# Performance work log

Hardware: AMD Instinct MI355X
Metric: run time of the kernel (lower is better)

Reference implementation:

```python
"""One layer of a hybrid post-norm (DeepNorm) decoder trunk.

Inputs:  x   (BATCH, SEQ, D_MODEL) float32 residual-stream input
         mem (BATCH, 256, D_MODEL) float32 memory tokens
         per-layer parameters stacked on a leading DEPTH axis; one T5 relative
         position bias table (32 buckets x 16 self-attention heads) shared by all layers.
Output:  (BATCH, SEQ, D_MODEL)

Per layer:
  h = x W_in + b_in, columns partitioned into two parallel head groups:
    A: sliding-window (128) GQA with learned per-head sinks (8 q heads, 2 kv heads)
    B: DSA sparse attention: lightning indexer -> top-k keys -> gathered MLA
       latent attention in MQA (absorbed) form (8 heads, latent rank 128)
  both self-attention groups add the shared T5 relative-position bias.
  x = LN(alpha*x + concat(A, B) W_o)
  x = LN(alpha*x + CrossAttn(x, mem))          4 heads over 256 memory tokens
  x = LN(alpha*x + relu(x W_up)^2 W_down)      squared-ReLU MLP
"""
import math
import jax, jax.numpy as jnp
from jax import lax
import numpy as np

D_MODEL = 1024
BATCH = 8
SEQ = 4096
DEPTH = 1

HEAD_DIM = 64
SWA_HEADS = 8
SWA_KV_HEADS = 2
SWA_WINDOW = 128
DSA_HEADS = 8
DSA_KV_RANK = 128
IDX_HEADS = 8
IDX_DIM = 64
IDX_TOPK_MAX = 256
DSA_QBLOCK = 128
REL_BUCKETS = 32
REL_MAX_DIST = 128
N_SELF_HEADS = SWA_HEADS + DSA_HEADS
MEM_LEN = 256
MEM_HEADS = 4
MEM_HEAD_DIM = D_MODEL // MEM_HEADS
D_FF = 4 * D_MODEL
DN_ALPHA = (2.0 * DEPTH) ** 0.25
DN_BETA = (8.0 * DEPTH) ** -0.25
LN_EPS = 1e-5
NEG_INF = -1e30
IN_SPLITS = (SWA_HEADS * HEAD_DIM,
             SWA_KV_HEADS * HEAD_DIM,
             SWA_KV_HEADS * HEAD_DIM,
             DSA_HEADS * HEAD_DIM,
             DSA_KV_RANK,
             IDX_HEADS * IDX_DIM,
             IDX_DIM,
             IDX_HEADS)
D_IN = sum(IN_SPLITS)
MIX_WIDTH = (SWA_HEADS + DSA_HEADS) * HEAD_DIM


def layer_norm(x, g, b):
    xf = x.astype(jnp.float32)
    mu = jnp.mean(xf, axis=-1, keepdims=True)
    var = jnp.mean(jnp.square(xf - mu), axis=-1, keepdims=True)
    return ((xf - mu) * lax.rsqrt(var + LN_EPS) * g.astype(jnp.float32) + b.astype(jnp.float32)).astype(x.dtype)


def rms_norm(x, g):
    xf = x.astype(jnp.float32)
    ms = jnp.mean(jnp.square(xf), axis=-1, keepdims=True)
    return (xf * lax.rsqrt(ms + LN_EPS) * g.astype(jnp.float32)).astype(x.dtype)


def rel_bucket(dist):
    """T5 unidirectional bucket of causal distance t - s (int32, clamped at 0)."""
    n = jnp.maximum(dist, 0)
    max_exact = REL_BUCKETS // 2
    nf = jnp.maximum(n, 1).astype(jnp.float32)
    large = max_exact + (jnp.log(nf / max_exact) / math.log(REL_MAX_DIST / max_exact)
                         * (REL_BUCKETS - max_exact)).astype(jnp.int32)
    large = jnp.minimum(large, REL_BUCKETS - 1)
    return jnp.where(n < max_exact, n, large)


def swa_sink_attention(q, k, v, sinks, rel_table):
    """q (B,T,Hq,dh); k,v (B,T,Hkv,dh); sinks (Hq,); rel_table (32,Hq). Banded blocks of width W."""
    B, T, Hq, dh = q.shape
    W = SWA_WINDOW
    nb = T // W
    Hkv = SWA_KV_HEADS
    G = Hq // Hkv
    qb = q.reshape(B, nb, W, Hkv, G, dh)

    def band_blocks(z):
        zp = jnp.pad(z, ((0, 0), (W, 0), (0, 0), (0, 0)))
        prev = zp[:, :T].reshape(B, nb, W, Hkv, dh)
        cur = z.reshape(B, nb, W, Hkv, dh)
        return jnp.concatenate([prev, cur], axis=2)

    kb = band_blocks(k)
    vb = band_blocks(v)
    s = jnp.einsum('bnqkgd,bnskd->bnkgqs', qb, kb,
                   preferred_element_type=jnp.float32) * (dh ** -0.5)
    qi = jnp.arange(W)[:, None]
    si = jnp.arange(2 * W)[None, :]
    rel = qi + W - si
    band = (rel >= 0) & (rel < W)
    has_prev = (jnp.arange(nb) > 0)[:, None, None] | (si >= W)[None]
    valid = band[None] & has_prev
    bias = rel_table[rel_bucket(rel)].astype(jnp.float32)
    bias = jnp.transpose(bias, (2, 0, 1)).reshape(Hkv, G, W, 2 * W)
    logits = jnp.where(valid[None, :, None, None, :, :], s + bias, NEG_INF)
    sink = sinks.astype(jnp.float32).reshape(Hkv, G)[:, :, None, None]
    m = jnp.maximum(jnp.max(logits, axis=-1, keepdims=True), sink)
    p = jnp.exp(logits - m)
    denom = jnp.sum(p, axis=-1, keepdims=True) + jnp.exp(sink - m)
    o = jnp.einsum('bnkgqs,bnskd->bnqkgd', (p / denom).astype(v.dtype), vb)
    return o.reshape(B, T, Hq * dh)


def dsa_attention(q, c_kv, iq, ik, iw, w_uk, w_uv, rel_table):
    """DSA: indexer top-k selection, then MLA attention (absorbed MQA form) over gathered latents.
    q (B,T,H,dh); c_kv (B,T,dc); iq (B,T,Hi,di); ik (B,T,di); iw (B,T,Hi);
    w_uk, w_uv (H,dc,dh); rel_table (32,H)."""
    B, T, H, dh = q.shape
    topk = min(IDX_TOPK_MAX, T // 4)
    QB = DSA_QBLOCK
    nb = T // QB
    q_lat = jnp.einsum('bthd,hcd->bthc', q, w_uk) * (dh ** -0.5)
    key_pos = jnp.arange(T)

    def to_blocks(z):
        return jnp.moveaxis(z.reshape(B, nb, QB, *z.shape[2:]), 1, 0)

    def block(args):
        ql, iqb, iwb, n = args
        t = n * QB + jnp.arange(QB)
        dots = jnp.einsum('bqhd,bsd->bqhs', iqb, ik,
                          preferred_element_type=jnp.float32) * (IDX_DIM ** -0.5)
        score = jnp.einsum('bqh,bqhs->bqs', iwb.astype(jnp.float32), jax.nn.relu(dots))
        causal = key_pos[None, :] <= t[:, None]
        score = jnp.where(causal[None], score, NEG_INF)
        _, idx = lax.top_k(score, topk)
        ok = idx <= t[None, :, None]
        sel = jax.vmap(lambda c, i: c[i])(c_kv, idx)
        logits = jnp.einsum('bqhc,bqkc->bhqk', ql, sel, preferred_element_type=jnp.float32)
        bias = rel_table[rel_bucket(t[None, :, None] - idx)].astype(jnp.float32)
        logits = jnp.where(ok[:, None], logits + jnp.moveaxis(bias, 3, 1), NEG_INF)
        p = jax.nn.softmax(logits, axis=-1).astype(sel.dtype)
        o_lat = jnp.einsum('bhqk,bqkc->bqhc', p, sel)
        return jnp.einsum('bqhc,hcd->bqhd', o_lat, w_uv)

    out = lax.map(block, (to_blocks(q_lat), to_blocks(iq), to_blocks(iw), jnp.arange(nb)))
    return jnp.moveaxis(out, 0, 1).reshape(B, T, H * dh)


def memory_cross_attention(x, mem, wq, bq, wkv, bkv, wo, bo):
    B, T, _ = x.shape
    M = mem.shape[1]
    q = (x @ wq + bq).reshape(B, T, MEM_HEADS, MEM_HEAD_DIM)
    kv = mem @ wkv + bkv
    k, v = jnp.split(kv, 2, axis=-1)
    k = k.reshape(B, M, MEM_HEADS, MEM_HEAD_DIM)
    v = v.reshape(B, M, MEM_HEADS, MEM_HEAD_DIM)
    s = jnp.einsum('bthd,bmhd->bhtm', q, k, preferred_element_type=jnp.float32) * (MEM_HEAD_DIM ** -0.5)
    p = jax.nn.softmax(s, axis=-1).astype(v.dtype)
    o = jnp.einsum('bhtm,bmhd->bthd', p, v).reshape(B, T, D_MODEL)
    return o @ wo + bo


def setup_inputs(seed: int = 0) -> dict:
    key = jax.random.key(seed)
    ks = jax.random.split(key, 40)
    f32 = jnp.float32

    def w(k, shape, fan_in, scale=1.0):
        return jax.random.normal(k, shape, f32) * (fan_in ** -0.5) * scale

    def gain(k, shape):
        return 1.0 + 0.05 * jax.random.normal(k, shape, f32)

    def small(k, shape):
        return 0.01 * jax.random.normal(k, shape, f32)

    L = DEPTH
    return {
        "x": jax.random.normal(ks[0], (BATCH, SEQ, D_MODEL), f32),
        "mem": jax.random.normal(ks[1], (BATCH, MEM_LEN, D_MODEL), f32),
        "ln_emb_g": gain(ks[2], (D_MODEL,)),
        "ln_emb_b": small(ks[3], (D_MODEL,)),
        "w_in": w(ks[4], (L, D_MODEL, D_IN), D_MODEL),
        "b_in": small(ks[5], (L, D_IN)),
        "swa_sinks": 0.5 * jax.random.normal(ks[6], (L, SWA_HEADS), f32),
        "dsa_kv_norm_g": gain(ks[7], (L, DSA_KV_RANK)),
        "dsa_w_uk": w(ks[8], (L, DSA_HEADS, DSA_KV_RANK, HEAD_DIM), DSA_KV_RANK),
        "dsa_w_uv": w(ks[9], (L, DSA_HEADS, DSA_KV_RANK, HEAD_DIM), DSA_KV_RANK),
        "idx_k_ln_g": gain(ks[10], (L, IDX_DIM)),
        "idx_k_ln_b": small(ks[11], (L, IDX_DIM)),
        "rel_bias": 0.5 * jax.random.normal(ks[12], (REL_BUCKETS, N_SELF_HEADS), f32),
        "w_o": w(ks[13], (L, MIX_WIDTH, D_MODEL), MIX_WIDTH, DN_BETA),
        "b_o": small(ks[14], (L, D_MODEL)),
        "ln1_g": gain(ks[15], (L, D_MODEL)),
        "ln1_b": small(ks[16], (L, D_MODEL)),
        "xa_wq": w(ks[17], (L, D_MODEL, D_MODEL), D_MODEL),
        "xa_bq": small(ks[18], (L, D_MODEL)),
        "xa_wkv": w(ks[19], (L, D_MODEL, 2 * D_MODEL), D_MODEL),
        "xa_bkv": small(ks[20], (L, 2 * D_MODEL)),
        "xa_wo": w(ks[21], (L, D_MODEL, D_MODEL), D_MODEL, DN_BETA),
        "xa_bo": small(ks[22], (L, D_MODEL)),
        "ln2_g": gain(ks[23], (L, D_MODEL)),
        "ln2_b": small(ks[24], (L, D_MODEL)),
        "w_up": w(ks[25], (L, D_MODEL, D_FF), D_MODEL),
        "b_up": small(ks[26], (L, D_FF)),
        "w_down": w(ks[27], (L, D_FF, D_MODEL), D_FF, DN_BETA),
        "b_down": small(ks[28], (L, D_MODEL)),
        "ln3_g": gain(ks[29], (L, D_MODEL)),
        "ln3_b": small(ks[30], (L, D_MODEL)),
    }


def reference(x, mem, ln_emb_g, ln_emb_b, w_in, b_in, swa_sinks, dsa_kv_norm_g, dsa_w_uk, dsa_w_uv,
              idx_k_ln_g, idx_k_ln_b, rel_bias, w_o, b_o, ln1_g, ln1_b, xa_wq, xa_bq, xa_wkv, xa_bkv,
              xa_wo, xa_bo, ln2_g, ln2_b, w_up, b_up, w_down, b_down, ln3_g, ln3_b):
    B, T, _ = x.shape
    offsets = [int(o) for o in np.cumsum(IN_SPLITS)[:-1]]
    rel_a = rel_bias[:, :SWA_HEADS]
    rel_b = rel_bias[:, SWA_HEADS:]
    x = layer_norm(x, ln_emb_g, ln_emb_b)
    for l in range(DEPTH):
        h = x @ w_in[l] + b_in[l]
        qa, ka, va, qb, cb, iq, ik, iw = jnp.split(h, offsets, axis=-1)
        qa = qa.reshape(B, T, SWA_HEADS, HEAD_DIM)
        ka = ka.reshape(B, T, SWA_KV_HEADS, HEAD_DIM)
        va = va.reshape(B, T, SWA_KV_HEADS, HEAD_DIM)
        out_a = swa_sink_attention(qa, ka, va, swa_sinks[l], rel_a)
        qb = qb.reshape(B, T, DSA_HEADS, HEAD_DIM)
        cb = rms_norm(cb, dsa_kv_norm_g[l])
        iq = iq.reshape(B, T, IDX_HEADS, IDX_DIM)
        ik = layer_norm(ik, idx_k_ln_g[l], idx_k_ln_b[l])
        iw = iw * (IDX_HEADS ** -0.5)
        out_b = dsa_attention(qb, cb, iq, ik, iw, dsa_w_uk[l], dsa_w_uv[l], rel_b)
        mix = jnp.concatenate([out_a, out_b], axis=-1) @ w_o[l] + b_o[l]
        x = layer_norm(DN_ALPHA * x + mix, ln1_g[l], ln1_b[l])
        ca = memory_cross_attention(x, mem, xa_wq[l], xa_bq[l], xa_wkv[l], xa_bkv[l], xa_wo[l], xa_bo[l])
        x = layer_norm(DN_ALPHA * x + ca, ln2_g[l], ln2_b[l])
        f = jnp.square(jax.nn.relu(x @ w_up[l] + b_up[l])) @ w_down[l] + b_down[l]
        x = layer_norm(DN_ALPHA * x + f, ln3_g[l], ln3_b[l])
    return x
```

## Files before the change

### kernel.hip

```cpp
#include <hip/hip_runtime.h>
#include <hip/hip_cooperative_groups.h>
#include <cstdio>
#include <cstdint>
namespace cg = cooperative_groups;

namespace pg8 {
#define PG8_LAS __attribute__((address_space(3)))
typedef unsigned short bf16_t;
typedef _Float16 bf16x8 __attribute__((ext_vector_type(8)));
typedef float f32x4 __attribute__((ext_vector_type(4)));
typedef unsigned u32x4 __attribute__((ext_vector_type(4)));
typedef unsigned u32x2 __attribute__((ext_vector_type(2)));
typedef float f32x2 __attribute__((ext_vector_type(2)));
typedef _Float16 f16x2 __attribute__((ext_vector_type(2)));
typedef _Float16 f16x4 __attribute__((ext_vector_type(4)));
constexpr int BM = 256, BK = 64, HALF = 128, HTB = HALF * BK * 2, STAGE_BYTES = 8 * HTB, NXCD = 8, WGM = 8;

__host__ __device__ __forceinline__ int lds_byte(int r, int c) { const int st = (r >> 4) * 2 + (c >> 5), rr = r & 15, cc = c & 31, ob = rr * 64 + cc * 2; return st * 1024 + (ob ^ (((ob >> 9) & 1) << 5)); }
__host__ __device__ __forceinline__ void stage_rc(int b, int& R, int& C) { const int st = b / 1024, sb = b % 1024, swz = sb ^ (((sb >> 9) & 1) << 5); R = (st >> 1) * 16 + swz / 64; C = (st & 1) * 32 + (swz % 64) / 2; }
__host__ __device__ __forceinline__ int perm32(int rho) { const int n = rho >> 4, i = rho & 15; return 8 * (i >> 2) + 4 * n + (i & 3); }

struct Unit { int pm, pn; };
struct Gemm { const bf16_t* A; const bf16_t* Bt; int M, N, K; };

// ... 176 lines not shown
            PG8_LDB(B0, 1, 0); PG8_LDB(B1, 1, 1); PG8_SCHED; PG8_LDA(At, 1, 0); PG8_STAGE(PG8_SA(0, 1), a2 + hstep, voffA);
            PG8_WAIT_V(8); PG8_WAIT_L(0); PG8_BAR; PG8_MMA(0, 0, At, B0); PG8_MMA(0, 1, At, B1); PG8_BAR; PG8_SCHED;
            PG8_LDA(At, 1, 1); PG8_STAGE(PG8_SB(1, 0), b3, voffB); PG8_STAGE(PG8_SB(1, 1), b3 + hstep, voffB); PG8_STAGE(PG8_SA(1, 0), a3, voffA);
            PG8_WAIT_V(8); PG8_WAIT_L(0); PG8_BAR; PG8_MMA(1, 0, At, B0); PG8_MMA(1, 1, At, B1); PG8_BAR; PG8_SCHED;
            } else {
            PG8_LDB(B0, 0, 0); PG8_SCHED; PG8_LDA(At, 0, 0); PG8_STAGE(PG8_SA(1, 1), a1 + hstep, voffA);
            PG8_WAIT_L(8); PG8_BAR; PG8_WAIT_L(0); PG8_MMA(0, 0, At, B0); PG8_BAR; PG8_SCHED;
            PG8_LDB(B1, 0, 1); PG8_STAGE(PG8_SB(0, 0), b2, voffB);
            PG8_BAR; PG8_WAIT_L(0); PG8_MMA(0, 1, At, B1); PG8_BAR;
            PG8_LDA(At, 0, 1); PG8_STAGE(PG8_SA(0, 0), a2, voffA);
            PG8_BAR; PG8_WAIT_L(0); PG8_MMA(1, 0, At, B0); PG8_BAR; PG8_SCHED;
            PG8_STAGE(PG8_SB(0, 1), b2 + hstep, voffB);
            PG8_WAIT_V(6); PG8_BAR; PG8_MMA(1, 1, At, B1); PG8_BAR;
            PG8_LDB(B0, 1, 0); PG8_SCHED; PG8_LDA(At, 1, 0); PG8_STAGE(PG8_SA(0, 1), a2 + hstep, voffA);
            PG8_WAIT_L(8); PG8_BAR; PG8_WAIT_L(0); PG8_MMA(0, 0, At, B0); PG8_BAR; PG8_SCHED;
            PG8_LDB(B1, 1, 1); PG8_STAGE(PG8_SB(1, 0), b3, voffB);
            PG8_BAR; PG8_WAIT_L(0); PG8_MMA(0, 1, At, B1); PG8_BAR;
            PG8_LDA(At, 1, 1); PG8_STAGE(PG8_SA(1, 0), a3, voffA);
            PG8_BAR; PG8_WAIT_L(0); PG8_MMA(1, 0, At, B0); PG8_BAR; PG8_SCHED;
            PG8_STAGE(PG8_SB(1, 1), b3 + hstep, voffB);
            PG8_WAIT_V(6); PG8_BAR; PG8_MMA(1, 1, At, B1); PG8_BAR;
            }
        }
        if constexpr (ALIGN_EPI) { if (wr == 0) PG8_BAR; }
        if constexpr (!Epi::AFTER_DRAIN) { E(acc, cur, wr, wc, fr, fq); S.done(cur); }
        if (!has_next) break;
#pragma unroll
        for (int a = 0; a < 2; ++a)
#pragma unroll
            for (int b = 0; b < 2; ++b)
#pragma unroll
                for (int m = 0; m < 4; ++m)
#pragma unroll
                    for (int n = 0; n < 2; ++n) acc[a][b][m][n] = (f32x4){0.f, 0.f, 0.f, 0.f};
        cur = nxt; cA = nA; cB = nB; ++ui;
        if constexpr (ALIGN_EPI) { if (wr == 1) PG8_BAR; }
    }
    PG8_WAIT_V(0);
    if constexpr (!ALIGN_EPI) { if (wr == 0) PG8_BAR; }
    PG8_BAR;
    if constexpr (Epi::AFTER_DRAIN) { E.fused(acc, cur, wr, wc, fr, fq, lds, wid, lane); S.done(cur); }
#undef PG8_SA
#undef PG8_SB
#undef PG8_STAGE
#undef PG8_LDA
#undef PG8_LDB
#undef PG8_MMA
#undef PG8_WAIT_V
#undef PG8_WAIT_L
#undef PG8_BAR
#undef PG8_SCHED
}

}

constexpr int NB = 8, T = 4096, M = NB * T, D = 1024, DIN = 1992, NIN = 2560, MIXK = 1536, FF = 4096, MEML = 256, MROWS = NB * MEML;
constexpr int RAWT = 7;
constexpr float LN_EPS = 1e-5f, DN_ALPHA = 1.189207115002721f;
constexpr float NEG_INF = -1e30f;
constexpr size_t MiB = 1u << 20;
constexpr size_t WS_CTL = 0, CTL_BYTES = 1 * MiB;
constexpr size_t WS_RELB = 1 * MiB;
constexpr size_t WS_BINP = 1 * MiB + 65536;
constexpr size_t WS_BT_IN = 2 * MiB, WS_BT_O = 7 * MiB, WS_BT_Q = 10 * MiB, WS_BT_KV = 12 * MiB, WS_BT_WO = 16 * MiB, WS_BT_UP = 18 * MiB, WS_BT_DN = 26 * MiB;
constexpr size_t WS_MEM16 = 34 * MiB, WS_KVM = 38 * MiB;
constexpr size_t WS_X16 = 48 * MiB, WS_MIX = 112 * MiB, WS_H = 208 * MiB, WS_RAW = 368 * MiB, WS_SCR = 368 * MiB, WS_CB = 496 * MiB, WS_IK = 504 * MiB, WS_IW = 508 * MiB;
constexpr size_t WS_Q2 = 208 * MiB, WS_O2 = 272 * MiB, WS_HFF = 208 * MiB, WS_END = 510 * MiB;

typedef unsigned short h16;
typedef _Float16 f16;
typedef _Float16 f16x2 __attribute__((ext_vector_type(2)));
typedef _Float16 f16x4 __attribute__((ext_vector_type(4)));
typedef _Float16 f16x8 __attribute__((ext_vector_type(8)));
typedef float f32x4 __attribute__((ext_vector_type(4)));
typedef float f32x2 __attribute__((ext_vector_type(2)));
typedef unsigned u32x4 __attribute__((ext_vector_type(4)));
typedef unsigned u32x2 __attribute__((ext_vector_type(2)));
#define LAS __attribute__((address_space(3)))
typedef float f32x16 __attribute__((ext_vector_type(16)));
typedef short v4i16 __attribute__((ext_vector_type(4)));
typedef short v8i16 __attribute__((ext_vector_type(8)));
typedef unsigned short u16x8 __attribute__((ext_vector_type(8)));
__device__ __forceinline__ unsigned off_b(unsigned row, unsigned ch) { return 256u * row + 16u * (ch ^ (((row & 3) << 2) | ((row >> 2) & 3))); }
__device__ __forceinline__ unsigned tr_addr16(unsigned lane, unsigned c, unsigned t) { const unsigned g = lane >> 4, q = (lane & 15) >> 2, p = lane & 3; return off_b(8 * g + 4 * t + q, 2 * c + (p >> 1)) + 8 * (p & 1); }

__device__ const unsigned char REL_BUCKET[129] = {0, 1, 2, 3, 4, 5, 6, 7, 8, 9, 10, 11, 12, 13, 14, 15, 16, 16, 16, 17, 17, 18, 18, 18, 19, 19, 19, 20, 20, 20, 20, 21, 21, 21, 21, 22, 22, 22, 22, 22, 23, 23, 23, 23, 23, 23, 24, 24, 24, 24, 24, 24, 25, 25, 25, 25, 25, 25, 25, 26, 26, 26, 26, 26, 26, 26, 26, 27, 27, 27, 27, 27, 27, 27, 27, 27, 27, 28, 28, 28, 28, 28, 28, 28, 28, 28, 28, 29, 29, 29, 29, 29, 29, 29, 29, 29, 29, 29, 29, 30, 30, 30, 30, 30, 30, 30, 30, 30, 30, 30, 30, 30, 30, 31, 31, 31, 31, 31, 31, 31, 31, 31, 31, 31, 31, 31, 31, 31, 31};

struct Params { const float* in[31]; float* out; unsigned char* ws; };
enum { I_X = 0, I_MEM, I_LNE_G, I_LNE_B, I_W_IN, I_B_IN, I_SINKS, I_KVN_G, I_W_UK, I_W_UV, I_IKLN_G, I_IKLN_B, I_REL, I_W_O, I_B_O, I_LN1_G, I_LN1_B, I_WQ, I_BQ, I_WKV, I_BKV, I_WO, I_BO,
       I_LN2_G, I_LN2_B, I_W_UP, I_B_UP, I_W_DN, I_B_DN, I_LN3_G, I_LN3_B };

__device__ __forceinline__ float wave_sum(float v) {
#pragma unroll
    for (int o = 1; o < 64; o <<= 1) v += __shfl_xor(v, o);
    return v;
}
__device__ __forceinline__ float wave_max(float v) {
#pragma unroll
    for (int o = 1; o < 64; o <<= 1) v = fmaxf(v, __shfl_xor(v, o));
    return v;
}
__device__ __forceinline__ int wave_sum_i(int v) {
#pragma unroll
    for (int o = 1; o < 64; o <<= 1) v += __shfl_xor(v, o);
    return v;
}
__device__ __forceinline__ unsigned pk2h(float lo, float hi) { return pg8::pk_f16(lo, hi); }
__device__ __forceinline__ float ld_sc1(const float* p) { return __hip_atomic_load(p, __ATOMIC_RELAXED, __HIP_MEMORY_SCOPE_AGENT); }

__device__ __forceinline__ void p0_transpose_item(const float* W, int ldw, int col0, h16* WT, int ldd, int row0, int nblk, LAS float* scr, int item, int lane) {
    const int kb = item / nblk, nb = item % nblk, k0 = 64 * kb, n0 = 32 * nb;
#pragma unroll 8
    for (int i = 0; i < 32; ++i) { const int kk = 2 * i + (lane >> 5); scr[kk * 33 + (lane & 31)] = W[(size_t)(k0 + kk) * ldw + col0 + n0 + (lane & 31)]; }
    asm volatile("s_waitcnt lgkmcnt(0)" ::: "memory");
    const int c = lane & 7;
#pragma unroll
    for (int j = 0; j < 4; ++j) { const int n = (lane >> 3) + 8 * j; const LAS float* s = scr + (8 * c) * 33 + n;
        u32x4 o; o.x = pk2h(s[0 * 33], s[1 * 33]); o.y = pk2h(s[2 * 33], s[3 * 33]); o.z = pk2h(s[4 * 33], s[5 * 33]); o.w = pk2h(s[6 * 33], s[7 * 33]);
        *(u32x4*)(WT + (size_t)(row0 + n0 + n) * ldd + k0 + 8 * c) = o; }
    asm volatile("s_waitcnt lgkmcnt(0)" ::: "memory");
}

template <bool OUT16> __device__ __forceinline__ void ln_row(const float* xrow, const float* g, const float* b, void* orow, int lane) {
    const f32x4* xr = (const f32x4*)xrow + lane;
    f32x4 v[4]; float s = 0.f;
#pragma unroll
    for (int j = 0; j < 4; ++j) { v[j] = xr[64 * j]; s += (v[j].x + v[j].y) + (v[j].z + v[j].w); }
    const float mean = wave_sum(s) * (1.f / D); float s2 = 0.f;
#pragma unroll
    for (int j = 0; j < 4; ++j) { v[j] = v[j] - mean; s2 += (v[j].x * v[j].x + v[j].y * v[j].y) + (v[j].z * v[j].z + v[j].w * v[j].w); }
    const float rstd = 1.f / sqrtf(wave_sum(s2) * (1.f / D) + LN_EPS);
#pragma unroll
    for (int j = 0; j < 4; ++j) { const f32x4 gg = ((const f32x4*)g)[lane + 64 * j], bb = ((const f32x4*)b)[lane + 64 * j]; const f32x4 o = v[j] * rstd * gg + bb;
        if (OUT16) { u32x2 w; w.x = pk2h(o.x, o.y); w.y = pk2h(o.z, o.w); ((u32x2*)orow)[lane + 64 * j] = w; }
        else ((f32x4*)orow)[lane + 64 * j] = o; }
}

__device__ __forceinline__ unsigned mono_key(float f) { unsigned b = __float_as_uint(f); if (b == 0x80000000u) b = 0u; return b ^ ((unsigned)((int)b >> 31) | 0x80000000u); }
__device__ __forceinline__ int wave_sum_dpp(int c) {
    int x = c;
    x += __builtin_amdgcn_update_dpp(0, x, 0x111, 0xf, 0xf, false);
    x += __builtin_amdgcn_update_dpp(0, x, 0x112, 0xf, 0xf, false);
    x += __builtin_amdgcn_update_dpp(0, x, 0x114, 0xf, 0xf, false);
    x += __builtin_amdgcn_update_dpp(0, x, 0x118, 0xf, 0xf, false);
    x += __builtin_amdgcn_update_dpp(0, x, 0x142, 0xa, 0xf, false);
    x += __builtin_amdgcn_update_dpp(0, x, 0x143, 0xc, 0xf, false);
    return __builtin_amdgcn_readlane(x, 63);
}
__device__ __forceinline__ int count_ge(const unsigned (&u)[64], unsigned cand, int ngrp) {
    int c = 0;
#pragma unroll
    for (int gq = 0; gq < 4; ++gq) if (gq < ngrp) {
#pragma unroll
        for (int jj = 0; jj < 16; ++jj) c += __popcll(__ballot(u[gq * 16 + jj] >= cand)); }
    return c;
}
__device__ __forceinline__ int select_topk(const unsigned (&u)[64], int n, int ngrp, LAS unsigned short* idx, int lane) {
    unsigned th = 0u; int need = 0;
    if (n > 256) {
        unsigned lo = 0u; bool exact = false;
        for (int bit = 31; bit >= 0; --bit) {
            const unsigned cand = lo | (1u << bit); const int c = count_ge(u, cand, ngrp);
            if (c == 256) { th = cand - 1u; need = 0; exact = true; break; }
            if (c > 256) lo = cand;
        }
        if (!exact) { th = lo; need = 256 - count_ge(u, lo + 1u, ngrp); }
    }
    int base = 0, tie_seen = 0;
    const unsigned long long lt = (1ull << lane) - 1ull;
#pragma unroll
    for (int gq = 0; gq < 4; ++gq) if (gq < ngrp) {
#pragma unroll
        for (int jj = 0; jj < 16; ++jj) {
            const int j = gq * 16 + jj;
            const bool gt = u[j] > th; const bool eq = (need > 0) && (u[j] == th);
            const unsigned long long meq = __ballot(eq);
            const int eq_rank = tie_seen + __popcll(meq & lt);
            const bool sel = gt || (eq && eq_rank < need);
            const unsigned long long msel = __ballot(sel);
            const int pos = base + __popcll(msel & lt);
            if (sel) idx[pos] = (unsigned short)(64 * j + lane);
            base += __popcll(msel); tie_seen += __popcll(meq);
        } }
    return base;
}

#define XB_TMO      128
#define XB_XCNT(j)  (256  + 64 * (j))
#define XB_XSUB(j)  (1280 + 64 * (j))
#define XB_XGEN(j)  (2304 + 64 * (j))
#define XB_TOP      3328
#define XB_TOPGEN   3392
#define XCD_BAR_WORDS 3456
#define XB_SPIN_CAP (1u << 18)

__device__ __forceinline__ unsigned xb_ld(unsigned* p)              { return __hip_atomic_load(p, __ATOMIC_RELAXED, __HIP_MEMORY_SCOPE_AGENT); }
__device__ __forceinline__ unsigned xb_add(unsigned* p, unsigned v) { return __hip_atomic_fetch_add(p, v, __ATOMIC_RELAXED, __HIP_MEMORY_SCOPE_AGENT); }
__device__ __forceinline__ unsigned xb_xcc_id() { return (unsigned)__builtin_amdgcn_s_getreg((3 << 11) | 20) & 0xFu; }
#define XB_SPIN(cond, bar) do { unsigned _sp = 0; while (cond) { __builtin_amdgcn_s_sleep(1); \
    if ((++_sp & 255u) == 0u) { if (xb_ld(&(bar)[XB_TMO])) break; if (_sp > XB_SPIN_CAP) { atomicAdd(&(bar)[XB_TMO], 1u); break; } } } } while (0)

struct XcdBarrier {
    unsigned* bar; unsigned x;
    volatile LAS unsigned* st;
};

__device__ __forceinline__ XcdBarrier xcd_barrier_post(unsigned* bar, volatile LAS unsigned* st) {
    XcdBarrier b; b.bar = bar; b.x = xb_xcc_id(); b.st = st;
    if (threadIdx.x == 0) (void)xb_add(&bar[XB_XCNT(b.x)], 1u);
    return b;
}
__device__ __forceinline__ void xcd_barrier_complete(unsigned* bar, unsigned x, unsigned& nloc, unsigned& nx) {
    const unsigned G = gridDim.x * gridDim.y * gridDim.z;
    unsigned sum, cnt, mine, sp = 0u;
    for (;;) {
        sum = 0u; cnt = 0u; mine = 0u;
#pragma unroll
        for (unsigned j = 0; j < 16; ++j) { const unsigned c = xb_ld(&bar[XB_XCNT(j)]); sum += c; cnt += (c > 0u) ? 1u : 0u; mine = (j == x) ? c : mine; }
        if (sum == G) break;
        __builtin_amdgcn_s_sleep(1);
        if ((++sp & 255u) == 0u) { if (xb_ld(&bar[XB_TMO])) break; if (sp > XB_SPIN_CAP) { atomicAdd(&bar[XB_TMO], 1u); break; } }
    }
    nloc = mine > 0u ? mine : 1u; nx = cnt > 0u ? cnt : 1u;
}

__device__ __forceinline__ void xcd_barrier(const XcdBarrier& b) {
    asm volatile("s_waitcnt vmcnt(0)" ::: "memory");
    __syncthreads();
    if (threadIdx.x == 0) {
        unsigned* bar = b.bar;
        __builtin_amdgcn_s_waitcnt(0);
        unsigned nloc = b.st[0], nx = b.st[1];
        if (nloc == 0u) { xcd_barrier_complete(bar, b.x, nloc, nx); b.st[0] = nloc; b.st[1] = nx; }
        const unsigned old = xb_add(&bar[XB_XSUB(b.x)], 1u);
        const unsigned gen = old / nloc;
        if (old + 1u == (gen + 1u) * nloc) {
            __builtin_amdgcn_fence(__ATOMIC_RELEASE, "agent");
            asm volatile("s_waitcnt vmcnt(0)" ::: "memory");
            const unsigned og = xb_add(&bar[XB_TOP], 1u);
            const unsigned tg = og / nx;
            if (og + 1u == (tg + 1u) * nx) xb_add(&bar[XB_TOPGEN], 1u);
            else XB_SPIN(xb_ld(&bar[XB_TOPGEN]) == tg, bar);
            __builtin_amdgcn_fence(__ATOMIC_ACQUIRE, "agent");
            xb_add(&bar[XB_XGEN(b.x)], 1u);
            asm volatile("s_waitcnt vmcnt(0)" ::: "memory");
        } else {
            XB_SPIN(xb_ld(&bar[XB_XGEN(b.x)]) == gen, bar);
            __builtin_amdgcn_fence(__ATOMIC_ACQUIRE, "agent");
            asm volatile("s_waitcnt vmcnt(0)" ::: "memory");
        }
    }
    __syncthreads();
}

#ifndef PHM
#define PHM 0xFFFF
#endif
constexpr int NWAVES = 8, NTHREADS = 512;
constexpr int LDS_BYTES = 147456;

__global__ void __launch_bounds__(NTHREADS, 2) fwd_kernel(Params p) {
    extern __shared__ __attribute__((aligned(16))) unsigned char lds_raw[];
    LAS unsigned char* lds = (LAS unsigned char*)lds_raw;
    int tid = threadIdx.x, lane = tid & 63; const int wave = __builtin_amdgcn_readfirstlane(tid >> 6);
    volatile LAS unsigned* MISC = (volatile LAS unsigned*)(lds + LDS_BYTES - 256);
    if (tid < 64) MISC[tid] = 0u;
    __syncthreads();
    const XcdBarrier xbar = xcd_barrier_post((unsigned*)(p.ws + WS_CTL) + 4096, MISC + 8);
#define GSYNC() do { xcd_barrier(xbar); asm volatile("" : "+v"(lane), "+v"(tid)); } while (0)
    const int G = gridDim.x, gw = blockIdx.x * NWAVES + wave, NGW = G * NWAVES;
    unsigned char* ws = p.ws;
    float* RELB = (float*)(ws + WS_RELB); float* BINP = (float*)(ws + WS_BINP);
    h16* BT_IN = (h16*)(ws + WS_BT_IN); h16* BT_O = (h16*)(ws + WS_BT_O); h16* BT_Q = (h16*)(ws + WS_BT_Q); h16* BT_KV = (h16*)(ws + WS_BT_KV);
    h16* BT_WO = (h16*)(ws + WS_BT_WO); h16* BT_UP = (h16*)(ws + WS_BT_UP); h16* BT_DN = (h16*)(ws + WS_BT_DN);
    h16* MEM16 = (h16*)(ws + WS_MEM16); h16* KM = (h16*)(ws + WS_KVM); h16* VT = (h16*)(ws + WS_KVM + 4 * MiB); h16* X16 = (h16*)(ws + WS_X16); h16* MIX = (h16*)(ws + WS_MIX); h16* H = (h16*)(ws + WS_H);
    float* RAW = (float*)(ws + WS_RAW); h16* CB = (h16*)(ws + WS_CB); h16* IK16 = (h16*)(ws + WS_IK); float* IW = (float*)(ws + WS_IW); float* SCR = (float*)(ws + WS_SCR);
    h16* Q2 = (h16*)(ws + WS_Q2); h16* O2 = (h16*)(ws + WS_O2); h16* HFF = (h16*)(ws + WS_HFF);
    float* PRE = p.out;

    if (PHM & 1) {
        LAS float* scr = (LAS float*)(lds + wave * 16384);
        const float* W_IN = p.in[I_W_IN];
        constexpr int J0 = 16 * 16, J1 = 16 * 8, J2 = 16 * 4, J3 = 16 * 2, J4 = 16 * 16, J5 = 8 * 32, J6 = 16 * 32, J7 = 16 * 64, J8 = 16 * 32, J9 = 16 * 128, J10 = 64 * 32;
        constexpr int NIT = J0 + J1 + J2 + J3 + J4 + J5 + J6 + J7 + J8 + J9 + J10;
        for (int it = gw; it < NIT; it += NGW) {
            int r = it;
            if (r < J0) { p0_transpose_item(W_IN, DIN, 0, BT_IN, D, 0, 16, scr, r, lane); continue; } r -= J0;
            if (r < J1) { p0_transpose_item(W_IN, DIN, 512, BT_IN, D, 512, 8, scr, r, lane); continue; } r -= J1;
            if (r < J2) { p0_transpose_item(W_IN, DIN, 1280, BT_IN, D, 1792, 4, scr, r, lane); continue; } r -= J2;
            if (r < J3) { p0_transpose_item(W_IN, DIN, 1920, BT_IN, D, 1920, 2, scr, r, lane); continue; } r -= J3;
            if (r < J4) { p0_transpose_item(W_IN, DIN, 1408, BT_IN, D, 2048, 16, scr, r, lane); continue; } r -= J4;
            if (r < J5) { p0_transpose_item(p.in[I_W_O], D, 0, BT_O, MIXK, 0, 32, scr, r, lane); continue; } r -= J5;
            if (r < J6) { p0_transpose_item(p.in[I_WQ], D, 0, BT_Q, D, 0, 32, scr, r, lane); continue; } r -= J6;
            if (r < J7) { p0_transpose_item(p.in[I_WKV], 2 * D, 0, BT_KV, D, 0, 64, scr, r, lane); continue; } r -= J7;
            if (r < J8) { p0_transpose_item(p.in[I_WO], D, 0, BT_WO, D, 0, 32, scr, r, lane); continue; } r -= J8;
            if (r < J9) { p0_transpose_item(p.in[I_W_UP], FF, 0, BT_UP, D, 0, 128, scr, r, lane); continue; } r -= J9;
            p0_transpose_item(p.in[I_W_DN], D, 0, BT_DN, FF, 0, 32, scr, r, lane);
        }
        const float* WUK = p.in[I_W_UK]; const float* WUV = p.in[I_W_UV]; const float* W_O = p.in[I_W_O];
        for (int it = gw; it < 1024 * 16; it += NGW) {
            const int n = it >> 4, k = ((it & 15) << 6) + lane, h = n >> 7;
            const float* wr = W_IN + (size_t)k * DIN + 768 + 64 * h; const float* ur = WUK + (size_t)n * 64;
            float a = 0.f;
#pragma unroll 8
            for (int d = 0; d < 64; ++d) a += wr[d] * ur[d];
            ((f16*)BT_IN)[(size_t)(768 + n) * D + k] = (f16)(a * 0.125f);
        }
        for (int it = gw; it < 1024 * 16; it += NGW) {
// ... 60 lines not shown
        LAS float* relb_s = (LAS float*)(lds + 65536 + 16384);
        LAS int* s_item = (LAS int*)(lds + 65536 + 16384 + 4224);
        LAS float* rba_s = (LAS float*)(lds + 86400);
        for (int i = tid; i < 8 * 132; i += NTHREADS) relb_s[i] = RELB[8 * 132 + i];
        for (int i = tid; i < 8 * 128; i += NTHREADS) rba_s[i] = RELB[(i >> 7) * 132 + (i & 127)];
        float* SCRW = SCR + (size_t)blockIdx.x * (32 * 4096);
        unsigned* qctr = (unsigned*)(ws + WS_CTL) + 64;
        for (;;) {
            __syncthreads();
            if (tid == 0) *s_item = (int)atomicAdd(qctr, 1u);
            __syncthreads();
            const int item = *s_item;
            if (item >= NB * 128 + 512) break;
            if (item >= NB * 128) {
                const int unit = item - NB * 128, kvh = unit & 1, n = (unit >> 1) & 31, b = unit >> 6;
                LAS unsigned char* Ks = lds;
                LAS unsigned char* Vt = lds + 32768;
                asm volatile("" : "+v"(lane), "+v"(tid));
#pragma unroll
                for (int i = 0; i < 4; ++i) {
                    const int pz = tid + 512 * i, r = pz >> 3, ch = pz & 7;
                    u32x4 kv = (u32x4){0u, 0u, 0u, 0u}, vv = (u32x4){0u, 0u, 0u, 0u};
                    if (n > 0 || r >= 128) { const f16* src = (const f16*)H + (size_t)(b * T + 128 * (n - 1) + r) * NIN + 512 + kvh * 64 + 8 * ch; kv = *(const u32x4*)src; vv = *(const u32x4*)(src + 128); }
                    *(LAS u32x4*)(Ks + r * 128 + ((ch ^ ((r >> 1) & 7)) << 4)) = kv;
                    LAS unsigned short* vd = (LAS unsigned short*)(Vt + (8 * ch) * 520 + r * 2);
                    vd[0 * 260] = (unsigned short)(vv.x & 0xffffu); vd[1 * 260] = (unsigned short)(vv.x >> 16); vd[2 * 260] = (unsigned short)(vv.y & 0xffffu); vd[3 * 260] = (unsigned short)(vv.y >> 16);
                    vd[4 * 260] = (unsigned short)(vv.z & 0xffffu); vd[5 * 260] = (unsigned short)(vv.z >> 16); vd[6 * 260] = (unsigned short)(vv.w & 0xffffu); vd[7 * 260] = (unsigned short)(vv.w >> 16);
                }
                __syncthreads();
                const int c = lane & 31, hi = lane >> 5, hd = 4 * kvh + (wave & 3), qhalf = wave >> 2;
                const float sink = p.in[I_SINKS][hd];
                const LAS float* rbh = rba_s + hd * 128;
#pragma unroll 1
                for (int sb = 0; sb < 2; ++sb) {
                    const int j0 = 2 * qhalf + sb, q0 = 32 * j0;
                    const size_t mrow = (size_t)(b * T + 128 * n + q0 + c);
                    f16x8 qf[4];
#pragma unroll
                    for (int ks = 0; ks < 4; ++ks) qf[ks] = *(const f16x8*)((const f16*)H + mrow * NIN + hd * 64 + 16 * ks + 8 * hi);
                    f32x16 S[5];
#pragma unroll
                    for (int jt = 0; jt < 5; ++jt) {
#pragma unroll
                        for (int r = 0; r < 16; ++r) S[jt][r] = 0.f;
#pragma unroll
                        for (int ks = 0; ks < 4; ++ks) {
                            const f16x8 a = *(const LAS f16x8*)(Ks + (32 * (j0 + jt) + c) * 128 + (((2 * ks + hi) ^ ((c >> 1) & 7)) << 4));
                            S[jt] = __builtin_amdgcn_mfma_f32_32x32x16_f16(a, qf[ks], S[jt], 0, 0, 0);
                        }
                    }
                    float mx = sink;
#pragma unroll
                    for (int jt = 0; jt < 5; ++jt)
#pragma unroll
                        for (int r = 0; r < 16; ++r) {
                            const int si = 32 * (j0 + jt) + (r & 3) + 8 * (r >> 2) + 4 * hi; const int rel = q0 + c + 128 - si;
                            const bool valid = (rel >= 0) && (rel < 128) && (n > 0 || si >= 128);
                            const float l = valid ? S[jt][r] * 0.125f + rbh[rel & 127] : NEG_INF;
                            S[jt][r] = l; mx = fmaxf(mx, l);
                        }
                    mx = fmaxf(mx, __shfl_xor(mx, 32));
                    float sum = 0.f;
#pragma unroll
                    for (int jt = 0; jt < 5; ++jt)
#pragma unroll
                        for (int r = 0; r < 16; ++r) { const float e = __expf(S[jt][r] - mx); S[jt][r] = e; sum += e; }
                    sum += __shfl_xor(sum, 32);
                    const float inv = 1.f / (sum + __expf(sink - mx));
                    f32x16 o[2];
#pragma unroll
                    for (int dt = 0; dt < 2; ++dt)
#pragma unroll
                        for (int r = 0; r < 16; ++r) o[dt][r] = 0.f;
#pragma unroll
                    for (int jt = 0; jt < 5; ++jt)
#pragma unroll
                        for (int s = 0; s < 2; ++s) {
                            f16x8 pb;
#pragma unroll
                            for (int j = 0; j < 8; ++j) pb[j] = (f16)S[jt][8 * s + j];
#pragma unroll
                            for (int dt = 0; dt < 2; ++dt) {
                                const LAS unsigned char* vp = Vt + (32 * dt + c) * 520 + (32 * (j0 + jt) + 16 * s + 4 * hi) * 2;
                                const f16x4 v0 = *(const LAS f16x4*)vp, v1 = *(const LAS f16x4*)(vp + 16);
                                const f16x8 av = (f16x8){v0[0], v0[1], v0[2], v0[3], v1[0], v1[1], v1[2], v1[3]};
                                o[dt] = __builtin_amdgcn_mfma_f32_32x32x16_f16(av, pb, o[dt], 0, 0, 0);
                            }
                        }
                    f16* op = (f16*)MIX + mrow * MIXK + hd * 64 + 4 * hi;
#pragma unroll
                    for (int dt = 0; dt < 2; ++dt)
#pragma unroll
                        for (int rq = 0; rq < 4; ++rq) { u32x2 w; w.x = pk2h(o[dt][4 * rq] * inv, o[dt][4 * rq + 1] * inv); w.y = pk2h(o[dt][4 * rq + 2] * inv, o[dt][4 * rq + 3] * inv); *(u32x2*)(op + 32 * dt + 8 * rq) = w; }
                }
                continue;
            }
            const int qb32 = 127 - (item >> 3), b = item & 7;
            const int m0 = b * T + 32 * qb32;
            asm volatile("" : "+v"(lane));
            const int c32 = lane & 31, hi = lane >> 5;
            {
                f16x8 bq[8][4];
                const f16* iqp = (const f16*)H + (size_t)(m0 + c32) * NIN + 2048 + 8 * hi;
#pragma unroll
                for (int h = 0; h < 8; ++h)
#pragma unroll
                    for (int ks = 0; ks < 4; ++ks) bq[h][ks] = *(const f16x8*)(iqp + h * 64 + ks * 16);
                float iwv[8];
                { const f32x4 w0 = *(const f32x4*)(IW + (size_t)(m0 + c32) * 8), w1 = *(const f32x4*)(IW + (size_t)(m0 + c32) * 8 + 4);
                  iwv[0] = w0.x; iwv[1] = w0.y; iwv[2] = w0.z; iwv[3] = w0.w; iwv[4] = w1.x; iwv[5] = w1.y; iwv[6] = w1.z; iwv[7] = w1.w; }
                for (int kt = wave; kt <= qb32; kt += 8) {
                    const f16* ikp = (const f16*)IK16 + (size_t)(b * T + kt * 32 + c32) * 64 + 8 * hi;
                    f16x8 ak[4];
#pragma unroll
                    for (int ks = 0; ks < 4; ++ks) ak[ks] = *(const f16x8*)(ikp + ks * 16);
                    float sc[16];
#pragma unroll
                    for (int r = 0; r < 16; ++r) sc[r] = 0.f;
#pragma unroll
                    for (int h = 0; h < 8; ++h) {
                        f32x16 acc;
#pragma unroll
                        for (int r = 0; r < 16; ++r) acc[r] = 0.f;
#pragma unroll
                        for (int ks = 0; ks < 4; ++ks) acc = __builtin_amdgcn_mfma_f32_32x32x16_f16(ak[ks], bq[h][ks], acc, 0, 0, 0);
#pragma unroll
                        for (int r = 0; r < 16; ++r) { const int ai = __float_as_int(acc[r]); sc[r] += iwv[h] * __int_as_float(ai < 0 ? 0 : ai); }
#pragma unroll
                        for (int r = 0; r < 16; ++r) asm volatile("" : "+v"(sc[r]));
                    }
                    float* sp = SCRW + (size_t)c32 * 4096 + kt * 32 + 4 * hi;
#pragma unroll
                    for (int i = 0; i < 4; ++i) *(f32x4*)(sp + 8 * i) = (f32x4){sc[4 * i], sc[4 * i + 1], sc[4 * i + 2], sc[4 * i + 3]};
                }
            }
            asm volatile("s_waitcnt vmcnt(0)" ::: "memory");
            __syncthreads();
#pragma unroll 1
            for (int qi = 0; qi < 4; ++qi) {
                const int q = 4 * wave + qi, t = 32 * qb32 + q, m = m0 + q;
                int lane_o = lane; asm volatile("" : "+v"(lane_o));
                const int head = lane_o & 15, g = lane_o >> 4;
                LAS unsigned char* gb = lds + wave * 8192;
                LAS unsigned short* idxq = idx_all + q * 256;
                int cnt;
                {
                    unsigned u[64];
                    const float* sb = SCRW + (size_t)q * 4096 + lane; asm volatile("" : "+v"(sb));
                    const int ngrp = (t >> 10) + 1;
#pragma unroll
                    for (int gq = 0; gq < 4; ++gq) {
                        if (gq < ngrp) {
#pragma unroll
                            for (int jj = 0; jj < 16; ++jj) { const int j = gq * 16 + jj; const float v = ld_sc1(sb + 64 * j); u[j] = (64 * j + lane <= t) ? mono_key(v) : 0u; }
                        } else {
#pragma unroll
                            for (int jj = 0; jj < 16; ++jj) u[gq * 16 + jj] = 0u;
                        }
                    }
                    cnt = select_topk(u, t + 1, ngrp, idxq, lane);
                    for (int e = cnt + lane; e < 256; e += 64) idxq[e] = 0;
                }
                asm volatile("s_waitcnt lgkmcnt(0)" ::: "memory");
                {
                    f16x8 qf[4];
                    { const f16* qp = (const f16*)H + (size_t)m * NIN + 768 + (head & 7) * 128 + 8 * g;
#pragma unroll
                      for (int ks = 0; ks < 4; ++ks) { f16x8 v = *(const f16x8*)(qp + 32 * ks); if (head >= 8) v = (f16x8){0, 0, 0, 0, 0, 0, 0, 0}; qf[ks] = v; } }
                    const f16* cbb = (const f16*)CB + (size_t)(b * T) * 128 + (lane_o & 15) * 8;
                    u32x4 gr[8];
#pragma unroll
                    for (int i = 0; i < 8; ++i) { const int s = (int)idxq[4 * i + g]; gr[i] = *(const u32x4*)(cbb + (size_t)s * 128); }
                    float m_run = -3.0e38f, l_part = 0.f;
                    f32x4 o[8];
#pragma unroll
                    for (int ct = 0; ct < 8; ++ct) o[ct] = (f32x4){0.f, 0.f, 0.f, 0.f};
                    const int rowA0 = 8 * ((lane_o & 15) >> 2) + (lane_o & 3);
                    const LAS float* rbh = relb_s + (head & 7) * 132;
#pragma unroll 1
                    for (int chunk = 0; chunk < 8; ++chunk) {
#pragma unroll
                        for (int i = 0; i < 8; ++i) *(LAS u32x4*)(gb + off_b(4 * i + g, lane & 15)) = gr[i];
                        if (chunk < 7) {
#pragma unroll
                            for (int i = 0; i < 8; ++i) { const int s = (int)idxq[(chunk + 1) * 32 + 4 * i + g]; gr[i] = *(const u32x4*)(cbb + (size_t)s * 128); }
                        }
                        f32x4 S0 = (f32x4){0.f, 0.f, 0.f, 0.f}, S1 = (f32x4){0.f, 0.f, 0.f, 0.f};
#pragma unroll
                        for (int ks = 0; ks < 4; ++ks) {
                            const f16x8 a0 = *(const LAS f16x8*)(gb + off_b(rowA0, 4 * ks + g)), a1 = *(const LAS f16x8*)(gb + off_b(rowA0 + 4, 4 * ks + g));
                            S0 = __builtin_amdgcn_mfma_f32_16x16x32_f16(a0, qf[ks], S0, 0, 0, 0);
                            S1 = __builtin_amdgcn_mfma_f32_16x16x32_f16(a1, qf[ks], S1, 0, 0, 0);
                        }
                        const u16x8 myi = *(const LAS u16x8*)(idxq + chunk * 32 + 8 * g);
                        float lg[8];
#pragma unroll
                        for (int j = 0; j < 8; ++j) { const int s = (int)myi[j]; int dist = t - s; dist = dist > 128 ? 128 : dist; const float sv = (j < 4) ? S0[j & 3] : S1[j & 3];
                            lg[j] = (chunk * 32 + 8 * g + j < cnt) ? sv + rbh[dist] : NEG_INF; }
                        float mx = fmaxf(fmaxf(fmaxf(lg[0], lg[1]), fmaxf(lg[2], lg[3])), fmaxf(fmaxf(lg[4], lg[5]), fmaxf(lg[6], lg[7])));
                        mx = fmaxf(mx, __shfl_xor(mx, 16)); mx = fmaxf(mx, __shfl_xor(mx, 32));
                        const float m_new = fmaxf(m_run, mx); const float scl = __expf(m_run - m_new); m_run = m_new;
                        float pr[8]; float ps = 0.f;
#pragma unroll
                        for (int j = 0; j < 8; ++j) { pr[j] = __expf(lg[j] - m_new); ps += pr[j]; }
                        l_part = l_part * scl + ps;
                        f16x8 pb;
#pragma unroll
                        for (int j = 0; j < 8; ++j) pb[j] = (f16)pr[j];
#pragma unroll
                        for (int ct = 0; ct < 8; ++ct) {
                            const v4i16 t0 = __builtin_amdgcn_ds_read_tr16_b64_v4i16((LAS v4i16*)(gb + tr_addr16(lane_o, ct, 0)));
                            const v4i16 t1 = __builtin_amdgcn_ds_read_tr16_b64_v4i16((LAS v4i16*)(gb + tr_addr16(lane_o, ct, 1)));
                            const v8i16 av = (v8i16){t0[0], t0[1], t0[2], t0[3], t1[0], t1[1], t1[2], t1[3]};
                            o[ct] = o[ct] * scl;
                            o[ct] = __builtin_amdgcn_mfma_f32_16x16x32_f16(__builtin_bit_cast(f16x8, av), pb, o[ct], 0, 0, 0);
                        }
                    }
                    float l_tot = l_part; l_tot += __shfl_xor(l_tot, 16); l_tot += __shfl_xor(l_tot, 32);
                    const float inv = 1.f / l_tot;
                    if (head < 8) {
                        f16* op = (f16*)MIX + (size_t)m * MIXK + 512 + head * 128 + 4 * g;
#pragma unroll
                        for (int ct = 0; ct < 8; ++ct) { u32x2 w; w.x = pk2h(o[ct][0] * inv, o[ct][1] * inv); w.y = pk2h(o[ct][2] * inv, o[ct][3] * inv); *(u32x2*)(op + 16 * ct) = w; }
                    }
                }
            }
        }
    }
    GSYNC();

    if (PHM & 64) {
        pg8::Gemm g{MIX, BT_O, M, D, MIXK}; pg8::StaticOrder S; S.init(M, D, G, (int)blockIdx.x);
        pg8::EpiPre E{X16, PRE, D, p.in[I_B_O], DN_ALPHA};
        pg8::gemm_phase<pg8::EpiPre, pg8::StaticOrder, true, true>(lds, g, S, E);
    }
    GSYNC();
    for (int m = gw; m < M; m += NGW) ln_row<true>(PRE + (size_t)m * D, p.in[I_LN1_G], p.in[I_LN1_B], X16 + (size_t)m * D, lane);
    GSYNC();

    if (PHM & 128) {
        pg8::Gemm g{X16, BT_Q, M, D, D}; pg8::StaticOrder S; S.init(M, D, G, (int)blockIdx.x);
        pg8::EpiF16<0> E{Q2, D, p.in[I_BQ]};
        pg8::gemm_phase<pg8::EpiF16<0>, pg8::StaticOrder, true, true>(lds, g, S, E);
    }
    GSYNC();

    if (PHM & 256) {
        LAS unsigned char* Ks = lds;
        LAS unsigned char* Vs = lds + 32768;
        const int q16 = lane & 15, g = lane >> 4;
        for (int unit = blockIdx.x; unit < 1024; unit += G) {
            const int qblk = unit & 31, head = (unit >> 5) & 3, b = unit >> 7;
            const size_t mrow = (size_t)b * T + qblk * 128 + wave * 16 + q16;
            f16x8 qf[8];
#pragma unroll
            for (int ks = 0; ks < 8; ++ks) qf[ks] = *(const f16x8*)((const f16*)Q2 + mrow * D + head * 256 + 32 * ks + 8 * g);
            f32x4 o[16];
#pragma unroll
            for (int dt = 0; dt < 16; ++dt) o[dt] = (f32x4){0.f, 0.f, 0.f, 0.f};
            float m_run = -3.0e38f, l_part = 0.f;
#pragma unroll 1
            for (int c = 0; c < 4; ++c) {
                __syncthreads();
#pragma unroll
                for (int i = 0; i < 4; ++i) {
                    const int pz = tid + 512 * i;
                    { const int r = pz >> 5, ch = pz & 31;
                      const u32x4 v = *(const u32x4*)((const f16*)KM + (size_t)(b * MEML + 64 * c + r) * D + head * 256 + 8 * ch);
                      *(LAS u32x4*)(Ks + r * 512 + ((ch ^ (r & 15)) << 4)) = v; }
                    { const int d = pz >> 3, pc = pz & 7;
                      const u32x4 v = *(const u32x4*)((const f16*)VT + (size_t)((b * 4 + head) * 256 + d) * MEML + 64 * c + 8 * pc);
                      *(LAS u32x4*)(Vs + d * 144 + pc * 16) = v; }
                }
                __syncthreads();
                f32x4 S[4];
#pragma unroll
                for (int u = 0; u < 4; ++u) {
                    S[u] = (f32x4){0.f, 0.f, 0.f, 0.f};
#pragma unroll
                    for (int ks = 0; ks < 8; ++ks) {
                        const f16x8 a = *(const LAS f16x8*)(Ks + (16 * u + q16) * 512 + (((4 * ks + g) ^ q16) << 4));
                        S[u] = __builtin_amdgcn_mfma_f32_16x16x32_f16(a, qf[ks], S[u], 0, 0, 0);
                    }
                }
                float mx = -3.0e38f;
#pragma unroll
                for (int u = 0; u < 4; ++u)
#pragma unroll
                    for (int r = 0; r < 4; ++r) { S[u][r] *= 0.0625f; mx = fmaxf(mx, S[u][r]); }
                mx = fmaxf(mx, __shfl_xor(mx, 16)); mx = fmaxf(mx, __shfl_xor(mx, 32));
                const float m_new = fmaxf(m_run, mx); const float scl = __expf(m_run - m_new); m_run = m_new;
                float ps = 0.f;
#pragma unroll
                for (int u = 0; u < 4; ++u)
#pragma unroll
                    for (int r = 0; r < 4; ++r) { S[u][r] = __expf(S[u][r] - m_new); ps += S[u][r]; }
                l_part = l_part * scl + ps;
                f16x8 pb[2];
#pragma unroll
                for (int v = 0; v < 2; ++v)
#pragma unroll
                    for (int j = 0; j < 4; ++j) { pb[v][j] = (f16)S[2 * v][j]; pb[v][4 + j] = (f16)S[2 * v + 1][j]; }
#pragma unroll
                for (int dt = 0; dt < 16; ++dt) {
                    o[dt] = o[dt] * scl;
#pragma unroll
                    for (int v = 0; v < 2; ++v) {
                        const LAS unsigned char* vp = Vs + (16 * dt + q16) * 144 + (32 * v + 4 * g) * 2;
                        const f16x4 v0 = *(const LAS f16x4*)vp, v1 = *(const LAS f16x4*)(vp + 32);
                        const f16x8 av = (f16x8){v0[0], v0[1], v0[2], v0[3], v1[0], v1[1], v1[2], v1[3]};
                        o[dt] = __builtin_amdgcn_mfma_f32_16x16x32_f16(av, pb[v], o[dt], 0, 0, 0);
                    }
                }
            }
            float l_tot = l_part; l_tot += __shfl_xor(l_tot, 16); l_tot += __shfl_xor(l_tot, 32);
            const float inv = 1.f / l_tot;
            f16* op = (f16*)O2 + mrow * D + head * 256 + 4 * g;
#pragma unroll
            for (int dt = 0; dt < 16; ++dt) { u32x2 w; w.x = pk2h(o[dt][0] * inv, o[dt][1] * inv); w.y = pk2h(o[dt][2] * inv, o[dt][3] * inv); *(u32x2*)(op + 16 * dt) = w; }
        }
    }
    GSYNC();

    if (PHM & 512) {
        pg8::Gemm g{O2, BT_WO, M, D, D}; pg8::StaticOrder S; S.init(M, D, G, (int)blockIdx.x);
        pg8::EpiPre E{X16, PRE, D, p.in[I_BO], DN_ALPHA};
        pg8::gemm_phase<pg8::EpiPre, pg8::StaticOrder, true, true>(lds, g, S, E);
    }
    GSYNC();
    for (int m = gw; m < M; m += NGW) ln_row<true>(PRE + (size_t)m * D, p.in[I_LN2_G], p.in[I_LN2_B], X16 + (size_t)m * D, lane);
    GSYNC();

    if (PHM & 1024) {
        pg8::Gemm g{X16, BT_UP, M, FF, D}; pg8::StaticOrder S; S.init(M, FF, G, (int)blockIdx.x);
        pg8::EpiF16<2> E{HFF, FF, p.in[I_B_UP]};
        pg8::gemm_phase<pg8::EpiF16<2>, pg8::StaticOrder, true, true>(lds, g, S, E);
    }
    GSYNC();
    if (PHM & 2048) {
        pg8::Gemm g{HFF, BT_DN, M, D, FF}; pg8::StaticOrder S; S.init(M, D, G, (int)blockIdx.x);
        pg8::EpiPre E{X16, PRE, D, p.in[I_B_DN], DN_ALPHA};
        pg8::gemm_phase<pg8::EpiPre, pg8::StaticOrder, true, true>(lds, g, S, E);
    }
    GSYNC();
    for (int m = gw; m < M; m += NGW) ln_row<false>(PRE + (size_t)m * D, p.in[I_LN3_G], p.in[I_LN3_B], p.out + (size_t)m * D, lane);
}

extern "C" void kernel_launch(void* const* d_in, const int* in_sizes, int n_in, void* d_out, int out_size, void* d_ws, size_t ws_size, hipStream_t stream) {
    static int grid = 0;
    if (grid == 0) {
        if (n_in != 31 || out_size != M * D || ws_size < WS_END) { fprintf(stderr, "kernel_launch: unexpected shapes (n_in %d, out %d, ws %zu)\n", n_in, out_size, ws_size); grid = -1; return; }
        int dev = 0, cus = 0, per_cu = 0;
        hipGetDevice(&dev); hipDeviceGetAttribute(&cus, hipDeviceAttributeMultiprocessorCount, dev);
        hipFuncSetAttribute((const void*)fwd_kernel, hipFuncAttributeMaxDynamicSharedMemorySize, LDS_BYTES);
        hipOccupancyMaxActiveBlocksPerMultiprocessor(&per_cu, (const void*)fwd_kernel, NTHREADS, LDS_BYTES);
        if (per_cu < 1) { fprintf(stderr, "kernel_launch: occupancy query says %d blocks per CU\n", per_cu); grid = -1; return; }
        grid = cus;
    }
    if (grid < 0) return;
    hipMemsetAsync((char*)d_ws + WS_CTL, 0, CTL_BYTES, stream);
    Params p{};
    for (int i = 0; i < 31; ++i) p.in[i] = (const float*)d_in[i];
    p.out = (float*)d_out; p.ws = (unsigned char*)d_ws;
    void* args[] = {&p};
    hipError_t e = hipLaunchCooperativeKernel((const void*)fwd_kernel, dim3(grid), dim3(NTHREADS), args, LDS_BYTES, stream);
    if (e != hipSuccess) fprintf(stderr, "cooperative launch failed: %s (grid %d)\n", hipGetErrorString(e), grid);
}
```

Before: 2.238 ms.

## Deepen DSA gather prefetch to two chunks and use DPP sums in top-k counting

The latent-row gather for sparse attention now double-buffers two 32-key chunks in registers, so each global gather is issued two chunks ahead and has more latency cover. Top-k threshold counting replaces the per-element ballot+popcount with a per-lane count and one DPP wave reduction per call. Score loading is split into a pure load pass followed by a key-conversion pass so all loads can be in flight before they are used. Together these raise VGPR pressure (16 u32x4 prefetch registers plus 64 keys), which may lower occupancy or cause spills.

```diff
diff --git a/kernel.hip b/kernel.hip
--- a/kernel.hip
+++ b/kernel.hip
@@ -352,8 +352,8 @@
 #pragma unroll
     for (int gq = 0; gq < 4; ++gq) if (gq < ngrp) {
 #pragma unroll
-        for (int jj = 0; jj < 16; ++jj) c += __popcll(__ballot(u[gq * 16 + jj] >= cand)); }
-    return c;
+        for (int jj = 0; jj < 16; ++jj) c += (u[gq * 16 + jj] >= cand) ? 1 : 0; }
+    return wave_sum_dpp(c);
 }
 __device__ __forceinline__ int select_topk(const unsigned (&u)[64], int n, int ngrp, LAS unsigned short* idx, int lane) {
     unsigned th = 0u; int need = 0;
@@ -720,10 +720,17 @@
                     for (int gq = 0; gq < 4; ++gq) {
                         if (gq < ngrp) {
 #pragma unroll
-                            for (int jj = 0; jj < 16; ++jj) { const int j = gq * 16 + jj; const float v = ld_sc1(sb + 64 * j); u[j] = (64 * j + lane <= t) ? mono_key(v) : 0u; }
+                            for (int jj = 0; jj < 16; ++jj) { const int j = gq * 16 + jj; u[j] = __float_as_uint(ld_sc1(sb + 64 * j)); }
                         } else {
 #pragma unroll
                             for (int jj = 0; jj < 16; ++jj) u[gq * 16 + jj] = 0u;
+                        }
+                    }
+#pragma unroll
+                    for (int gq = 0; gq < 4; ++gq) {
+                        if (gq < ngrp) {
+#pragma unroll
+                            for (int jj = 0; jj < 16; ++jj) { const int j = gq * 16 + jj; u[j] = (64 * j + lane <= t) ? mono_key(__uint_as_float(u[j])) : 0u; }
                         }
                     }
                     cnt = select_topk(u, t + 1, ngrp, idxq, lane);
@@ -736,9 +743,11 @@
 #pragma unroll
                       for (int ks = 0; ks < 4; ++ks) { f16x8 v = *(const f16x8*)(qp + 32 * ks); if (head >= 8) v = (f16x8){0, 0, 0, 0, 0, 0, 0, 0}; qf[ks] = v; } }
                     const f16* cbb = (const f16*)CB + (size_t)(b * T) * 128 + (lane_o & 15) * 8;
-                    u32x4 gr[8];
-#pragma unroll
-                    for (int i = 0; i < 8; ++i) { const int s = (int)idxq[4 * i + g]; gr[i] = *(const u32x4*)(cbb + (size_t)s * 128); }
+                    u32x4 gr[2][8];
+#pragma unroll
+                    for (int hf = 0; hf < 2; ++hf)
+#pragma unroll
+                        for (int i = 0; i < 8; ++i) { const int s = (int)idxq[hf * 32 + 4 * i + g]; gr[hf][i] = *(const u32x4*)(cbb + (size_t)s * 128); }
                     float m_run = -3.0e38f, l_part = 0.f;
                     f32x4 o[8];
 #pragma unroll
@@ -746,12 +755,15 @@
                     const int rowA0 = 8 * ((lane_o & 15) >> 2) + (lane_o & 3);
                     const LAS float* rbh = relb_s + (head & 7) * 132;
 #pragma unroll 1
-                    for (int chunk = 0; chunk < 8; ++chunk) {
-#pragma unroll
-                        for (int i = 0; i < 8; ++i) *(LAS u32x4*)(gb + off_b(4 * i + g, lane & 15)) = gr[i];
-                        if (chunk < 7) {
-#pragma unroll
-                            for (int i = 0; i < 8; ++i) { const int s = (int)idxq[(chunk + 1) * 32 + 4 * i + g]; gr[i] = *(const u32x4*)(cbb + (size_t)s * 128); }
+                    for (int cp = 0; cp < 4; ++cp) {
+#pragma unroll
+                      for (int hf = 0; hf < 2; ++hf) {
+                        const int chunk = 2 * cp + hf;
+#pragma unroll
+                        for (int i = 0; i < 8; ++i) *(LAS u32x4*)(gb + off_b(4 * i + g, lane_o & 15)) = gr[hf][i];
+                        if (cp < 3) {
+#pragma unroll
+                            for (int i = 0; i < 8; ++i) { const int s = (int)idxq[(chunk + 2) * 32 + 4 * i + g]; gr[hf][i] = *(const u32x4*)(cbb + (size_t)s * 128); }
                         }
                         f32x4 S0 = (f32x4){0.f, 0.f, 0.f, 0.f}, S1 = (f32x4){0.f, 0.f, 0.f, 0.f};
 #pragma unroll
@@ -783,6 +795,7 @@
                             o[ct] = o[ct] * scl;
                             o[ct] = __builtin_amdgcn_mfma_f32_16x16x32_f16(__builtin_bit_cast(f16x8, av), pb, o[ct], 0, 0, 0);
                         }
+                      }
                     }
                     float l_tot = l_part; l_tot += __shfl_xor(l_tot, 16); l_tot += __shfl_xor(l_tot, 32);
                     const float inv = 1.f / l_tot;
```

Result: faster. 2.081 ms (-7.0%).
